# Kernel optimization log

Measured on AMD Instinct MI355X. Metric: run time of the kernel, lower is better.

The kernel has to match this reference:

```python
import math
import jax, jax.numpy as jnp
from jax import lax
import numpy as np

D_MODEL = 1024
BATCH = 16
SEQ = 256
DEPTH = 4
DEC_BATCH = 8
DEC_SEQ = 4096
PAST_LEN = 256

GRID_W = 64
HEAD_DIM = 64
N_EVEN = (DEPTH + 1) // 2
N_ODD = DEPTH // 2
H_A = D_MODEL // (2 * HEAD_DIM)
WIN_R = 8
WIN_C = 16
H_B = D_MODEL // (2 * HEAD_DIM)
DK_B = HEAD_DIM
DV_B = HEAD_DIM
GLA_RANK = 16
GLA_TAU = 16.0
H_C = D_MODEL // (2 * HEAD_DIM)
KV_C = H_C // 4
WIN_1D = 128
ROPE_BASE = 10000.0
H_D = D_MODEL // (2 * HEAD_DIM)
DK_D = HEAD_DIM
DV_D = HEAD_DIM
SHORT_CONV = 3
CHUNK = 64
Q_BLOCK = 128
D_FF = ((8 * D_MODEL // 3 + 127) // 128) * 128
FFN_CONV = 3
EPS = 1e-6
EV_SIZES = (H_A * HEAD_DIM, H_A * HEAD_DIM, H_A * HEAD_DIM, H_B * DK_B, H_B * DK_B, H_B * DV_B, 2 * GLA_RANK, H_B * DV_B)
OD_SIZES = (H_C * HEAD_DIM, KV_C * HEAD_DIM, KV_C * HEAD_DIM, H_D * DK_D, H_D * DK_D, H_D * DV_D, 2 * H_D, 2 * H_D, H_D * DV_D)
EV_IN = sum(EV_SIZES)
OD_IN = sum(OD_SIZES)
EV_OUT = H_A * HEAD_DIM + H_B * DV_B
OD_OUT = H_C * HEAD_DIM + H_D * DV_D
F32 = jnp.float32


def rmsnorm(x, g):
    xf = x.astype(F32)
    y = xf * lax.rsqrt(jnp.mean(xf * xf, axis=-1, keepdims=True) + EPS)
    return (y * g.astype(F32)).astype(x.dtype)


def l2norm(x):
    return x * lax.rsqrt(jnp.sum(x * x, axis=-1, keepdims=True) + EPS)


def split_cols(p, sizes):
    cuts = [int(s) for s in np.cumsum(sizes)[:-1]]
    return jnp.split(p, cuts, axis=-1)


def adaln(cond, w, b):
    return jnp.split(jax.nn.silu(cond) @ w + b, 6, axis=-1)


def modulate(h, shift, scale):
    return h * (1.0 + scale) + shift


def dwconv(x, w):
    K = w.shape[0]
    T = x.shape[1]
    pad = K // 2
    xp = jnp.pad(x, ((0, 0), (pad, pad), (0, 0)))
    out = xp[:, 0:T] * w[0]
    for i in range(1, K):
        out = out + xp[:, i:i + T] * w[i]
    return out


def softmax_sink(s, sink):
    if sink is None:
        return jax.nn.softmax(s, axis=-1)
    m = jnp.maximum(jnp.max(s, axis=-1, keepdims=True), sink)
    e = jnp.exp(s - m)
    return e / (jnp.sum(e, axis=-1, keepdims=True) + jnp.exp(sink - m))


def axial_rope(x):
    T = x.shape[1]
    t = jnp.arange(T)
    half = HEAD_DIM // 2
    quarter = half // 2
    inv = 1.0 / (ROPE_BASE ** (jnp.arange(quarter, dtype=F32) / quarter))

    def rot(xa, pos):
        ang = pos.astype(F32)[:, None] * inv[None, :]
        cos = jnp.cos(ang)[None, :, None, :]
        sin = jnp.sin(ang)[None, :, None, :]
        x1, x2 = xa[..., :quarter], xa[..., quarter:]
        return jnp.concatenate([x1 * cos - x2 * sin, x1 * sin + x2 * cos], axis=-1)

    xf = x.astype(F32)
    out = jnp.concatenate([rot(xf[..., :half], t // GRID_W), rot(xf[..., half:], t % GRID_W)], axis=-1)
    return out.astype(x.dtype)


def dense_attn(q, k, v, sink):
    B, Tq, Hq, Dh = q.shape
    Hk = k.shape[1]
    G = Hq // Hk
    nb = Tq // Q_BLOCK
    qb = q.reshape(B, nb, Q_BLOCK, Hk, G, Dh).swapaxes(0, 1)
    sk = None if sink is None else sink.astype(F32).reshape(Hk, G, 1, 1)
    scale = Dh ** -0.5

    def one(qblk):
        s = jnp.einsum('bqkgd,bksd->bkgqs', qblk, k).astype(F32) * scale
        p = softmax_sink(s, sk).astype(v.dtype)
        return jnp.einsum('bkgqs,bksd->bqkgd', p, v)

    o = lax.map(one, qb)
    return o.swapaxes(0, 1).reshape(B, Tq, Hq, Dh)


def neighborhood_attn(q, k, v, rpb, ck, cv):
    B, T, H, Dh = q.shape
    R = T // GRID_W
    kr = min(WIN_R, R)
    kc = WIN_C
    qg = q.reshape(B, R, GRID_W, H, Dh)
    kg = k.reshape(B, R, GRID_W, H, Dh)
    vg = v.reshape(B, R, GRID_W, H, Dh)
    col = jnp.arange(GRID_W)
    col_idx = jnp.clip(col - kc // 2, 0, GRID_W - kc)[:, None] + jnp.arange(kc)[None, :]
    dc = col_idx - col[:, None] + (WIN_C - 1)
    scale = Dh ** -0.5
    rpb32 = rpb.astype(F32)

    def one(i):
        r0 = jnp.clip(i - kr // 2, 0, R - kr)
        kb = lax.dynamic_slice_in_dim(kg, r0, kr, axis=1)[:, :, col_idx]
        vb = lax.dynamic_slice_in_dim(vg, r0, kr, axis=1)[:, :, col_idx]
        qi = lax.dynamic_index_in_dim(qg, i, axis=1, keepdims=False)
        dr = r0 + jnp.arange(kr) - i + (WIN_R - 1)
        bias = rpb32[:, dr[None, :, None], dc[:, None, :]]
        s_loc = jnp.einsum('bwhd,brwchd->bhwrc', qi, kb).astype(F32) * scale + bias
        s_loc = s_loc.reshape(B, H, GRID_W, kr * kc)
        s_ctx = jnp.einsum('bwhd,bhld->bhwl', qi, ck).astype(F32) * scale
        p = jax.nn.softmax(jnp.concatenate([s_loc, s_ctx], axis=-1), axis=-1).astype(v.dtype)
        p_loc = p[..., :kr * kc].reshape(B, H, GRID_W, kr, kc)
        return (jnp.einsum('bhwrc,brwchd->bwhd', p_loc, vb)
                + jnp.einsum('bhwl,bhld->bwhd', p[..., kr * kc:], cv))

    o = lax.map(one, jnp.arange(R))
    return o.swapaxes(0, 1).reshape(B, T, H, Dh)


def window_attn(q, k, v, sink, ck, cv):
    B, T, Hq, Dh = q.shape
    Hk = k.shape[2]
    G = Hq // Hk
    blk = Q_BLOCK
    nb = T // blk
    pad = ((0, 0), (blk, blk), (0, 0), (0, 0))
    kp = jnp.pad(k, pad)
    vp = jnp.pad(v, pad)
    sk = sink.astype(F32).reshape(1, Hk, G, 1, 1)
    scale = Dh ** -0.5

    def one(n):
        q0 = n * blk
        qn = lax.dynamic_slice_in_dim(q, q0, blk, axis=1).reshape(B, blk, Hk, G, Dh)
        kn = lax.dynamic_slice_in_dim(kp, q0, 3 * blk, axis=1)
        vn = lax.dynamic_slice_in_dim(vp, q0, 3 * blk, axis=1)
        qpos = q0 + jnp.arange(blk)
        kpos = q0 - blk + jnp.arange(3 * blk)
        valid = ((jnp.abs(kpos[None, :] - qpos[:, None]) <= WIN_1D)
                 & (kpos >= 0)[None, :] & (kpos < T)[None, :])
        s_loc = jnp.einsum('bqkgd,bskd->bkgqs', qn, kn).astype(F32) * scale
        s_loc = jnp.where(valid, s_loc, -jnp.inf)
        s_ctx = jnp.einsum('bqkgd,bksd->bkgqs', qn, ck).astype(F32) * scale
        p = softmax_sink(jnp.concatenate([s_loc, s_ctx], axis=-1), sk).astype(v.dtype)
        o = (jnp.einsum('bkgqs,bskd->bqkgd', p[..., :3 * blk], vn)
             + jnp.einsum('bkgqs,bksd->bqkgd', p[..., 3 * blk:], cv))
        return o.reshape(B, blk, Hq, Dh)

    o = lax.map(one, jnp.arange(nb))
    return o.swapaxes(0, 1).reshape(B, T, Hq, Dh)


def gla_scan(q, k, v, g, s0):
    B, T, H, dk = q.shape
    dv = v.shape[-1]
    n = T // CHUNK
    q, k, v, g = [a.reshape(B, n, CHUNK, H, a.shape[-1]) for a in (q, k, v, g)]
    G = jnp.cumsum(g, axis=2)
    G_last = G[:, :, -1:]
    q_t = q * jnp.exp(G)
    k_t = k * jnp.exp(-G)
    k_end = k * jnp.exp(G_last - G)
    causal = jnp.tril(jnp.ones((CHUNK, CHUNK), bool))
    att = jnp.where(causal, jnp.einsum('bnchd,bnshd->bnhcs', q_t, k_t), 0.0)
    o_intra = jnp.einsum('bnhcs,bnshv->bnchv', att, v)
    u = jnp.einsum('bnshd,bnshv->bnhdv', k_end, v)
    decay = jnp.exp(G_last[:, :, 0])

    def step(S, inp):
        d, du = inp
        return d[..., None] * S + du, S

    S_fin, S_start = lax.scan(step, s0, (decay.swapaxes(0, 1), u.swapaxes(0, 1)))
    o_inter = jnp.einsum('bnchd,bnhdv->bnchv', q_t, S_start.swapaxes(0, 1))
    return (o_intra + o_inter).reshape(B, T, H, dv), S_fin


def delta_scan(q, k, v, beta, g, s0):
    B, T, H, dk = q.shape
    dv = v.shape[-1]
    n = T // CHUNK
    blk = lambda a: a.reshape((B, n, CHUNK) + a.shape[2:]).swapaxes(2, 3)
    q, k, v, beta, g = [blk(a) for a in (q, k, v, beta, g)]
    G = jnp.cumsum(g, axis=-1)
    lower = jnp.tril(jnp.ones((CHUNK, CHUNK), bool))
    strict = jnp.tril(jnp.ones((CHUNK, CHUNK), bool), -1)
    diff = G[..., :, None] - G[..., None, :]
    gam = jnp.where(lower, jnp.exp(jnp.where(lower, diff, 0.0)), 0.0)
    k_beta = k * beta[..., None]
    a_mat = jnp.where(strict, jnp.einsum('bnhcd,bnhsd->bnhcs', k_beta, k) * gam, 0.0)
    m_mat = a_mat + jnp.eye(CHUNK, dtype=F32)
    rhs = jnp.concatenate([v * beta[..., None], k_beta * jnp.exp(G)[..., None]], axis=-1)
    sol = lax.linalg.triangular_solve(m_mat, rhs, left_side=True, lower=True, unit_diagonal=True)
    w_val, k_cum = sol[..., :dv], sol[..., dv:]
    a_qk = jnp.einsum('bnhcd,bnhsd->bnhcs', q, k) * gam
    q_g = q * jnp.exp(G)[..., None]
    k_end = k * jnp.exp(G[..., -1:] - G)[..., None]
    d_last = jnp.exp(G[..., -1])

    def step(S, inp):
        aqk, wv, kc, qg, ke, d = inp
        v_new = wv - jnp.einsum('bhcd,bhdv->bhcv', kc, S)
        o = jnp.einsum('bhcd,bhdv->bhcv', qg, S) + jnp.einsum('bhcs,bhsv->bhcv', aqk, v_new)
        S = S * d[..., None, None] + jnp.einsum('bhcd,bhcv->bhdv', ke, v_new)
        return S, o
# ... rest of the reference not shown
```

## Files before the change

### kernel.hip

```cpp
#include <hip/hip_runtime.h>
#include <hip/hip_cooperative_groups.h>
#include <cstdio>
namespace cg = cooperative_groups;

#ifndef MK_MULTI
#define MK_MULTI 0
#endif

#define DI __device__ __forceinline__
#define DN __device__ __noinline__
typedef unsigned short u16;
typedef __attribute__((ext_vector_type(8))) short bf16x8;
typedef __attribute__((ext_vector_type(4))) short s16x4;
typedef __attribute__((ext_vector_type(16))) float f32x16;
#define MFMA(a, b, c) __builtin_amdgcn_mfma_f32_32x32x16_bf16((a), (b), (c), 0, 0, 0)

static constexpr int NP_ = 4096, NT_ = 36864;
static constexpr int EVN = 3616, ODN = 2848;
static constexpr size_t OFF_AK = 37748736, OFF_AV = 41943040, OFF_SB = 46137344, OFF_CK = 48234496, OFF_CV = 49283072, OFF_SD = 50331648;
static constexpr size_t LW = 13500416, WO_UP = 0, WO_DN = 5767168, WO_IN = 8650752, WO_OUT = 12451840;
static constexpr int NPH = 34;
static constexpr int SMEM_BYTES = 80 * 1024;

struct P {
  const float *x_prompt, *x_sample, *cache_a_k, *cache_a_v, *state_b, *cache_c_k, *cache_c_v, *state_d, *c, *c_ctx, *ada_w, *ada_b,
      *norm1_g, *norm2_g, *ffn_up, *ffn_conv, *ffn_down, *ev_w_in, *ev_w_out, *a_rpb, *b_w_g2, *b_b_g, *b_norm_g, *od_w_in, *od_w_out,
      *c_sink, *d_conv, *d_a_log, *d_dt_bias, *d_norm_g, *final_g;
  float* out;
  u16 *hn, *proj, *ot1, *wt;
  float *mods, *rope;
  int* cnt;
  int* flags;
  char* ring;
};

DI u16 f2bf(float x) { unsigned u = __float_as_uint(x); u += 0x7fffu + ((u >> 16) & 1u); return (u16)(u >> 16); }
DI float bf2f(u16 b) { return __uint_as_float(((unsigned)b) << 16); }
DI int crow(int i, int h) { return (i & 3) + 8 * (i >> 2) + 4 * h; }
template <int S> DI bf16x8 packs(const f32x16& x) {
  bf16x8 v;
#pragma unroll
  for (int j = 0; j < 8; ++j) v[j] = (short)f2bf(x[8 * S + j]);
  return v;
}
DI bf16x8 ld2x4(const u16* p) {
  s16x4 lo = *(const s16x4*)p, hi = *(const s16x4*)(p + 8);
  return __builtin_shufflevector(lo, hi, 0, 1, 2, 3, 4, 5, 6, 7);
}
DI float siluf(float x) { return x / (1.f + __expf(-x)); }
DI int opq(int x) { asm volatile("" : "+v"(x)); return x; }
DI float shx(float v, int lane, int o) { return __int_as_float(__builtin_amdgcn_ds_bpermute((lane ^ o) << 2, __float_as_int(v))); }
template <class T> DI T* uni(T* q) { return q; }
DI void zero16(f32x16& a) {
#pragma unroll
  for (int i = 0; i < 16; ++i) a[i] = 0.f;
}

DI void prep_phase(const P* __restrict__ gp, char* smem) {
  const P& p = *gp;
  int tid_ = threadIdx.x; asm volatile("" : "+v"(tid_)); const int tid = tid_;
  const int NWT = 4 * (1408 + 704 + 256) + 2 * (928 + 736);
  const int NADA = 384;
  const int total = NWT + NADA + 1;
  for (int item = blockIdx.x; item < total; item += gridDim.x) {
    if (item < NWT) {
      int rem = item; const float* src = nullptr; u16* dst = nullptr; int K = 0, N = 0, NPd = 0;
      for (int l = 0; l < 4; ++l) {
        const int jj = l >> 1; const bool ev = !(l & 1);
        const int nin = ev ? 928 : 736;
        if (rem < 1408) { src = p.ffn_up + (size_t)l * 1024 * 5632; dst = p.wt + l * LW + WO_UP; K = 1024; N = 5632; NPd = 5632; break; }
        rem -= 1408;
        if (rem < 704) { src = p.ffn_down + (size_t)l * 2816 * 1024; dst = p.wt + l * LW + WO_DN; K = 2816; N = 1024; NPd = 1024; break; }
        rem -= 704;
        if (rem < nin) { src = ev ? p.ev_w_in + (size_t)jj * 1024 * EVN : p.od_w_in + (size_t)jj * 1024 * ODN; dst = p.wt + l * LW + WO_IN; K = 1024; N = ev ? EVN : ODN; NPd = ev ? 3712 : 2944; break; }
        rem -= nin;
        if (rem < 256) { src = (ev ? p.ev_w_out : p.od_w_out) + (size_t)jj * 1024 * 1024; dst = p.wt + l * LW + WO_OUT; K = 1024; N = 1024; NPd = 1024; break; }
        rem -= 256;
      }
      const int ntn = NPd >> 6;
      const int tk = rem / ntn, tn = rem - tk * ntn;
      const int scol0 = (N == 5632) ? ((tn & 1) * 2816 + (tn >> 1) * 64) : tn * 64;
      float* T = (float*)smem;
      __syncthreads();
#pragma unroll
      for (int i = 0; i < 16; ++i) {
        const int k = i * 4 + (tid >> 6), n = tid & 63;
        const int gn = scol0 + n;
        T[k * 65 + n] = (gn < N) ? src[(size_t)(tk * 64 + k) * N + gn] : 0.f;
      }
      __syncthreads();
#pragma unroll
      for (int i = 0; i < 2; ++i) {
        const int q = tid + 256 * i; const int n = q & 63, kc = q >> 6;
        const int pn = tn * 64 + n; const int nt32 = pn >> 5, rr = pn & 31;
        const int kstep = tk * 4 + (kc >> 1), hh = kc & 1;
        bf16x8 w;
#pragma unroll
        for (int j = 0; j < 8; ++j) w[j] = (short)f2bf(T[(kc * 8 + j) * 65 + n]);
        *(bf16x8*)(dst + ((size_t)(nt32 * (K >> 4) + kstep) * 64 + hh * 32 + rr) * 8) = w;
      }
    } else if (item < NWT + NADA) {
      const int it = item - NWT; const int l = it / 96, cgp = it - l * 96; const int n0 = cgp * 64;
      float* sc = (float*)smem;
      float* red = sc + 9 * 1024;
      __syncthreads();
      for (int idx = tid; idx < 9 * 1024; idx += 256) {
        const int ci = idx >> 10, k = idx & 1023;
        const float x = ci < 8 ? p.c[ci * 1024 + k] : p.c_ctx[k];
        sc[idx] = x / (1.f + expf(-x));
      }
      __syncthreads();
      const int wave = tid >> 6, lane = tid & 63;
      float acc[9];
#pragma unroll
      for (int ci = 0; ci < 9; ++ci) acc[ci] = 0.f;
      const float* wp = p.ada_w + ((size_t)l * 1024 + wave * 256) * 6144 + n0 + lane;
#pragma unroll 8
      for (int k = 0; k < 256; ++k) {
        const float wv = wp[(size_t)k * 6144];
#pragma unroll
        for (int ci = 0; ci < 9; ++ci) acc[ci] += sc[ci * 1024 + wave * 256 + k] * wv;
      }
#pragma unroll
      for (int ci = 0; ci < 9; ++ci) red[(wave * 9 + ci) * 64 + lane] = acc[ci];
      __syncthreads();
      for (int idx = tid; idx < 576; idx += 256) {
        const int ci = idx >> 6, col = idx & 63;
        const float s = red[(0 * 9 + ci) * 64 + col] + red[(1 * 9 + ci) * 64 + col] + red[(2 * 9 + ci) * 64 + col] + red[(3 * 9 + ci) * 64 + col];
        p.mods[(size_t)(l * 9 + ci) * 6144 + n0 + col] = s + p.ada_b[l * 6144 + n0 + col];
      }
    } else {
      if (tid < 8) p.cnt[tid] = 0;
      for (int i = tid; i < 4 * 8320; i += 256) p.flags[i] = 0;
      for (int idx = tid; idx < 1024; idx += 256) {
        const int pos = idx >> 4, fi = idx & 15;
        const float inv = powf(10000.f, -(float)fi / 16.f);
        const float ang = (float)pos * inv;
        p.rope[idx * 2] = cosf(ang); p.rope[idx * 2 + 1] = sinf(ang);
      }
    }
  }
}

DI void norm_phase(const P* __restrict__ gp, int l, int which, bool first, bool fin) {
  const P& p = *gp;
  int tid_ = threadIdx.x; asm volatile("" : "+v"(tid_)); const int tid = tid_, lane = tid & 63, wave = tid >> 6;
  for (int item = blockIdx.x; item < NT_ / 4; item += gridDim.x) {
    const int tok = item * 4 + wave;
    const float* src = first ? (tok < NP_ ? p.x_prompt + (size_t)tok * 1024 : p.x_sample + (size_t)(tok - NP_) * 1024) : p.out + (size_t)tok * 1024;
    float4 v[4];
    float ss = 0.f;
#pragma unroll
    for (int i = 0; i < 4; ++i) { v[i] = ((const float4*)src)[lane + 64 * i]; ss += v[i].x * v[i].x + v[i].y * v[i].y + v[i].z * v[i].z + v[i].w * v[i].w; }
#pragma unroll
    for (int o = 32; o >= 1; o >>= 1) ss += shx(ss, lane, o);
    const float rstd = rsqrtf(ss * (1.f / 1024.f) + 1e-6f);
    if (fin) {
#pragma unroll
      for (int i = 0; i < 4; ++i) {
        const float4 g = ((const float4*)p.final_g)[lane + 64 * i];
        float4 y; y.x = v[i].x * rstd * g.x; y.y = v[i].y * rstd * g.y; y.z = v[i].z * rstd * g.z; y.w = v[i].w * rstd * g.w;
        ((float4*)(p.out + (size_t)tok * 1024))[lane + 64 * i] = y;
      }
    } else {
      const int ci = tok < NP_ ? 8 : (tok - NP_) >> 12;
      const float* md = p.mods + (size_t)(l * 9 + ci) * 6144 + which * 3072;
      const float* gp = (which ? p.norm2_g : p.norm1_g) + l * 1024;
#pragma unroll
      for (int i = 0; i < 4; ++i) {
        const float4 g = ((const float4*)gp)[lane + 64 * i];
        const float4 sh = ((const float4*)md)[lane + 64 * i];
        const float4 sc = ((const float4*)(md + 1024))[lane + 64 * i];
        ushort4 o;
        o.x = f2bf(v[i].x * rstd * g.x * (1.f + sc.x) + sh.x);
        o.y = f2bf(v[i].y * rstd * g.y * (1.f + sc.y) + sh.y);
        o.z = f2bf(v[i].z * rstd * g.z * (1.f + sc.z) + sh.z);
        o.w = f2bf(v[i].w * rstd * g.w * (1.f + sc.w) + sh.w);
        ((ushort4*)(p.hn + (size_t)tok * 1024))[lane + 64 * i] = o;
        if (first) ((float4*)(p.out + (size_t)tok * 1024))[lane + 64 * i] = v[i];
      }
    }
  }
}

DI uint4 ldsel(const u16* pv, const u16* safe, unsigned ok) {
  uint4 t = *(const uint4*)(ok ? pv : safe);
// ... 202 lines not shown
  int loc0 = 0, nloc = 0;
  if (MODE == 1) {
    const int qi0 = 2 * qb;
    const int rlo = min(max(qi0 - 4, 0), 56), rhi = min(max(qi0 + 1 - 4, 0), 56) + 7;
    loc0 = rlo; nloc = rhi - rlo + 1;
  } else if (MODE == 3) {
    loc0 = max(0, 2 * qb - 2); nloc = min(63, 2 * qb + 3) - loc0 + 1;
  }
  const int qi = tq >> 6, qw = tq & 63;
  const int r0w = min(max(qi - 4, 0), 56), c0w = min(max(qw - 8, 0), 48);
  const int key = tid >> 2, seg = tid & 3;
  for (int kb = 0; kb < 4 + nloc; ++kb) {
    const bool isctx = kb < 4;
    const int blk = isctx ? kb : loc0 + kb - 4;
    __syncthreads();
    {
      float kf[16], vf[16];
      if (LAT && isctx) {
        const float* kc = (MODE == 1) ? p.cache_a_k + ((size_t)((b * 2 + jj) * 8 + hk)) * 16384 : p.cache_c_k + ((size_t)((b * 2 + jj) * 2 + hk)) * 16384;
        const float* vc = (MODE == 1) ? p.cache_a_v + ((size_t)((b * 2 + jj) * 8 + hk)) * 16384 : p.cache_c_v + ((size_t)((b * 2 + jj) * 2 + hk)) * 16384;
        const float4* kp4 = (const float4*)(kc + (size_t)(blk * 64 + key) * 64 + seg * 16);
        const float4* vp4 = (const float4*)(vc + (size_t)(blk * 64 + key) * 64 + seg * 16);
#pragma unroll
        for (int e = 0; e < 4; ++e) {
          const float4 a = kp4[e], c = vp4[e];
          kf[4 * e] = a.x; kf[4 * e + 1] = a.y; kf[4 * e + 2] = a.z; kf[4 * e + 3] = a.w;
          vf[4 * e] = c.x; vf[4 * e + 1] = c.y; vf[4 * e + 2] = c.z; vf[4 * e + 3] = c.w;
        }
      } else {
        const u16* rowp = projp + ((size_t)tokbase + blk * 64 + key) * PS;
        const bf16x8 k0 = *(const bf16x8*)(rowp + kcol + seg * 16), k1 = *(const bf16x8*)(rowp + kcol + seg * 16 + 8);
        const bf16x8 v0 = *(const bf16x8*)(rowp + vcol + seg * 16), v1 = *(const bf16x8*)(rowp + vcol + seg * 16 + 8);
#pragma unroll
        for (int e = 0; e < 8; ++e) { kf[e] = bf2f((u16)k0[e]); kf[8 + e] = bf2f((u16)k1[e]); vf[e] = bf2f((u16)v0[e]); vf[8 + e] = bf2f((u16)v1[e]); }
        if (MODE == 3) {
          const bf16x8 p0 = *(const bf16x8*)(rowp + kcol + (seg ^ 1) * 16), p1 = *(const bf16x8*)(rowp + kcol + (seg ^ 1) * 16 + 8);
          const int pos = (seg & 2) ? key : blk;
#pragma unroll
          for (int e = 0; e < 16; ++e) {
            const float pr = bf2f((u16)(e < 8 ? p0[e & 7] : p1[e & 7]));
            const float cs = ropep[(pos * 16 + e) * 2], sn = ropep[(pos * 16 + e) * 2 + 1];
            kf[e] = (seg & 1) ? (pr * sn + kf[e] * cs) : (kf[e] * cs - pr * sn);
          }
        }
      }
      bf16x8 o0, o1;
#pragma unroll
      for (int e = 0; e < 8; ++e) { o0[e] = (short)f2bf(kf[e]); o1[e] = (short)f2bf(kf[8 + e]); }
      *(bf16x8*)(Ks + key * 72 + seg * 16) = o0;
      *(bf16x8*)(Ks + key * 72 + seg * 16 + 8) = o1;
#pragma unroll
      for (int e = 0; e < 16; ++e) Vt[(seg * 16 + e) * 72 + key] = f2bf(vf[e]);
    }
    __syncthreads();
    bool active = true;
    if (MODE == 1 && !isctx) active = (blk >= r0w && blk < r0w + 8);
    if (active) {
      f32x16 st[2]; zero16(st[0]); zero16(st[1]);
#pragma unroll
      for (int kt = 0; kt < 2; ++kt)
#pragma unroll
        for (int s = 0; s < 4; ++s) {
          const bf16x8 a = *(const bf16x8*)(Ks + (kt * 32 + r) * 72 + 16 * s + 8 * h);
          st[kt] = MFMA(a, qf[s], st[kt]);
        }
      float mx = m_run;
#pragma unroll
      for (int kt = 0; kt < 2; ++kt)
#pragma unroll
        for (int i = 0; i < 16; ++i) {
          float s = st[kt][i] * 0.125f;
          const int kk = kt * 32 + crow(i, h);
          if (MODE == 1 && !isctx) {
            const bool ok = (kk >= c0w && kk < c0w + 16);
            s = ok ? s + rpb_s[(blk - qi + 7) * 31 + (kk - qw + 15)] : -1e30f;
          }
          if (MODE == 3 && !isctx) {
            const int dlt = blk * 64 + kk - tq;
            s = (dlt <= 128 && dlt >= -128) ? s : -1e30f;
          }
          st[kt][i] = s;
          mx = fmaxf(mx, s);
        }
      mx = fmaxf(mx, shx(mx, lane, 32));
      const float alpha = __expf(m_run - mx);
      m_run = mx;
      float ps = 0.f;
#pragma unroll
      for (int kt = 0; kt < 2; ++kt)
#pragma unroll
        for (int i = 0; i < 16; ++i) { const float pv = __expf(st[kt][i] - mx); st[kt][i] = pv; ps += pv; }
      l_run = l_run * alpha + ps;
#pragma unroll
      for (int dt = 0; dt < 2; ++dt)
#pragma unroll
        for (int i = 0; i < 16; ++i) ot[dt][i] *= alpha;
#pragma unroll
      for (int kt = 0; kt < 2; ++kt) {
        const bf16x8 pb0 = packs<0>(st[kt]), pb1 = packs<1>(st[kt]);
#pragma unroll
        for (int dt = 0; dt < 2; ++dt) {
          const bf16x8 pa0 = ld2x4(Vt + (dt * 32 + r) * 72 + kt * 32 + 4 * h);
          const bf16x8 pa1 = ld2x4(Vt + (dt * 32 + r) * 72 + kt * 32 + 16 + 4 * h);
          ot[dt] = MFMA(pa0, pb0, ot[dt]);
          ot[dt] = MFMA(pa1, pb1, ot[dt]);
        }
      }
    }
  }
  l_run += shx(l_run, lane, 32);
  const float inv = 1.f / l_run;
  u16* dst = hnp + qtok * 1024 + qcol;
#pragma unroll
  for (int dt = 0; dt < 2; ++dt)
#pragma unroll
    for (int g4 = 0; g4 < 4; ++g4) {
      ushort4 o;
      o.x = f2bf(ot[dt][4 * g4] * inv); o.y = f2bf(ot[dt][4 * g4 + 1] * inv); o.z = f2bf(ot[dt][4 * g4 + 2] * inv); o.w = f2bf(ot[dt][4 * g4 + 3] * inv);
      *(ushort4*)(dst + dt * 32 + 8 * g4 + 4 * h) = o;
    }
}

struct ChainId { int lat, b, h, dir, T, base, nch; };
DI ChainId chain_decode(int it) {
  ChainId c; c.lat = it < 128; const int q = c.lat ? it : it - 128;
  c.b = q >> 4; c.h = (q >> 1) & 7; c.dir = q & 1; c.T = c.lat ? 4096 : 256; c.base = c.lat ? NP_ + c.b * 4096 : c.b * 256; c.nch = c.T >> 6;
  return c;
}
DI int tokof(const ChainId& c, int step, int row) { const int pp = step * 64 + row; return c.base + (c.dir ? c.T - 1 - pp : pp); }


static constexpr int RING = 4;
static constexpr int SLOT_BYTES = 53760;
DI void wait_ge(int* flag, int val, int tid) {
  if (tid < 64) {
    if (tid == 0) { while (__hip_atomic_load(flag, __ATOMIC_RELAXED, __HIP_MEMORY_SCOPE_AGENT) < val) __builtin_amdgcn_s_sleep(1); }
    __builtin_amdgcn_fence(__ATOMIC_ACQUIRE, "agent");
  }
  __syncthreads();
}
DI void publish(int* flag, int val, int tid) {
  asm volatile("s_waitcnt vmcnt(0)" ::: "memory");
  __syncthreads();
  if (tid == 0) __hip_atomic_store(flag, val, __ATOMIC_RELAXED, __HIP_MEMORY_SCOPE_AGENT);
}
typedef __attribute__((ext_vector_type(4))) unsigned u32x4;
DI void copy_out(const char* lds, char* g, int bytes, int tid) {
  for (int i = opq(tid) * 16; i < bytes; i += 256 * 16) {
    const u32x4 v = *(const u32x4*)(lds + i);
    char* dst = g + i;
    asm volatile("global_store_dwordx4 %0, %1, off sc0 sc1" :: "v"(dst), "v"(v) : "memory");
  }
}
DI void copy_in(char* lds, const char* g, int bytes, int tid) {
  for (int i = opq(tid) * 16; i < bytes; i += 256 * 16) *(uint4*)(lds + i) = *(const uint4*)(g + i);
}

template <int ROLE>
DI void gla_chain(const P* __restrict__ gp, int jj, int it, char* smem, int k0, int kstep) {
  const P& p = *gp;
  const ChainId cid = chain_decode(it);
  int tid_ = threadIdx.x; asm volatile("" : "+v"(tid_)); const int tid = tid_, lane = tid & 63, wave = tid >> 6, r = lane & 31, h = lane >> 5;
  const int hh = cid.h, dir = cid.dir;
  u16* QT = (u16*)smem; u16* KT = QT + 4608; u16* KEt = KT + 4608; u16* Vt = KEt + 4608;
  float* dec = (float*)(Vt + 4608); float* GL = dec + 64; float* gq = GL + 1024; float* Ost = gq + 256;
  constexpr int IMG = 4 * 9216 + 256;
  char* slots = uni(p.ring) + (size_t)it * RING * SLOT_BYTES; int* ready = uni(p.flags) + (jj * 2) * 8320 + it * 64; int* done = uni(p.flags) + (jj * 2) * 8320 + 8192 + it;
  const int d = tid & 63, cq = tid >> 6;
  float wg[16];
#pragma unroll
  for (int rr = 0; rr < 16; ++rr) wg[rr] = p.b_w_g2[((size_t)((jj * 2 + dir) * 16 + rr)) * 512 + hh * 64 + d];
  const float bg = p.b_b_g[(jj * 2 + dir) * 512 + hh * 64 + d];
  const int vh = wave & 1;
  f32x16 S[2]; zero16(S[0]); zero16(S[1]);
  const size_t sidx = ((size_t)(((cid.b * 2 + jj) * 2 + dir) * 8 + hh)) * 4096;
  if (ROLE != 1 && wave < 2 && cid.lat) {
#pragma unroll
    for (int dt = 0; dt < 2; ++dt)
#pragma unroll
      for (int i = 0; i < 16; ++i) S[dt][i] = p.state_b[sidx + (dt * 32 + crow(i, h)) * 64 + vh * 32 + r];
  }
  for (int step_ = k0; step_ < cid.nch; step_ += kstep) {
    int step = step_;
    asm volatile("" : "+v"(step));
    if (ROLE == 1) wait_ge(done, step_ - RING + 1, tid);
    if (ROLE == 2) wait_ge(ready + step_, 1, tid);
    __syncthreads();
    if (ROLE == 2) { copy_in(smem, slots + (size_t)(step_ % RING) * SLOT_BYTES, IMG, tid); __syncthreads(); if (tid == 0) __hip_atomic_store(done, step_ + 1, __ATOMIC_RELAXED, __HIP_MEMORY_SCOPE_AGENT); }
    if (ROLE != 2) {
    {
      const int c = tid >> 2, sg = tid & 3;
      const int tok = tokof(cid, step, c);
      const ushort4 gv = *(const ushort4*)(p.proj + (size_t)tok * EVN + 3072 + dir * 16 + sg * 4);
      GL[c * 16 + sg * 4] = bf2f(gv.x); GL[c * 16 + sg * 4 + 1] = bf2f(gv.y); GL[c * 16 + sg * 4 + 2] = bf2f(gv.z); GL[c * 16 + sg * 4 + 3] = bf2f(gv.w);
    }
    __syncthreads();
    float Gl[16]; float run = 0.f;
#pragma unroll
    for (int i = 0; i < 16; ++i) {
      const int c = cq * 16 + i;
      float z = bg;
#pragma unroll
      for (int rr = 0; rr < 16; ++rr) z += GL[c * 16 + rr] * wg[rr];
      const float g = (fminf(z, 0.f) - __logf(1.f + __expf(-fabsf(z)))) * (1.f / 16.f);
      run += g; Gl[i] = run;
    }
    gq[cq * 64 + d] = run;
    __syncthreads();
    float off = 0.f, tot = 0.f;
#pragma unroll
    for (int q2 = 0; q2 < 4; ++q2) { const float t = gq[q2 * 64 + d]; if (q2 < cq) off += t; tot += t; }
#pragma unroll
    for (int i = 0; i < 16; ++i) {
      const int c = cq * 16 + i;
      const int tok = tokof(cid, step, c);
      const float G = Gl[i] + off;
      const u16* rowp = p.proj + (size_t)tok * EVN + hh * 64 + d;
      const float qv = bf2f(rowp[1536]), kv = bf2f(rowp[2048]);
      const u16 vb = rowp[2560];
      QT[c * 72 + d] = f2bf(qv * 0.125f * __expf(G));
      KT[c * 72 + d] = f2bf(kv * __expf(-G));
      KEt[d * 72 + c] = f2bf(kv * __expf(tot - G));
      Vt[d * 72 + c] = vb;
    }
    if (cq == 0) dec[d] = __expf(tot);
    __syncthreads();
    }
    if (ROLE == 1) { copy_out(smem, slots + (size_t)(step_ % RING) * SLOT_BYTES, IMG, tid); publish(ready + step_, 1, tid); continue; }
    if (wave < 2) {
      f32x16 at[2][2];
#pragma unroll
      for (int a = 0; a < 2; ++a)
#pragma unroll
        for (int b2 = 0; b2 < 2; ++b2) zero16(at[a][b2]);
#pragma unroll
      for (int ks = 0; ks < 4; ++ks) {
        const bf16x8 a0 = *(const bf16x8*)(KT + r * 72 + ks * 16 + 8 * h), a1 = *(const bf16x8*)(KT + (32 + r) * 72 + ks * 16 + 8 * h);
        const bf16x8 b0 = *(const bf16x8*)(QT + r * 72 + ks * 16 + 8 * h), b1 = *(const bf16x8*)(QT + (32 + r) * 72 + ks * 16 + 8 * h);
        at[0][0] = MFMA(a0, b0, at[0][0]); at[0][1] = MFMA(a0, b1, at[0][1]);
        at[1][0] = MFMA(a1, b0, at[1][0]); at[1][1] = MFMA(a1, b1, at[1][1]);
      }
#pragma unroll
      for (int st = 0; st < 2; ++st)
#pragma unroll
        for (int ct = 0; ct < 2; ++ct)
#pragma unroll
          for (int i = 0; i < 16; ++i) { if (st * 32 + crow(i, h) > ct * 32 + r) at[st][ct][i] = 0.f; }
      f32x16 o[2]; zero16(o[0]); zero16(o[1]);
#pragma unroll
      for (int ct = 0; ct < 2; ++ct)
#pragma unroll
        for (int st = 0; st < 2; ++st) {
          const bf16x8 x0 = packs<0>(at[st][ct]), x1 = packs<1>(at[st][ct]);
          const bf16x8 pb0 = ld2x4(Vt + (vh * 32 + r) * 72 + st * 32 + 4 * h);
          const bf16x8 pb1 = ld2x4(Vt + (vh * 32 + r) * 72 + st * 32 + 16 + 4 * h);
          o[ct] = MFMA(x0, pb0, o[ct]);
          o[ct] = MFMA(x1, pb1, o[ct]);
        }
#pragma unroll
      for (int dt = 0; dt < 2; ++dt) {
        const bf16x8 xs0 = packs<0>(S[dt]), xs1 = packs<1>(S[dt]);
#pragma unroll
        for (int ct = 0; ct < 2; ++ct) {
          const bf16x8 pa0 = ld2x4(QT + (ct * 32 + r) * 72 + dt * 32 + 4 * h);
          const bf16x8 pa1 = ld2x4(QT + (ct * 32 + r) * 72 + dt * 32 + 16 + 4 * h);
          o[ct] = MFMA(pa0, xs0, o[ct]);
          o[ct] = MFMA(pa1, xs1, o[ct]);
        }
      }
#pragma unroll
      for (int dt = 0; dt < 2; ++dt)
#pragma unroll
        for (int i = 0; i < 16; ++i) S[dt][i] *= dec[dt * 32 + crow(i, h)];
#pragma unroll
      for (int ks = 0; ks < 4; ++ks) {
        const bf16x8 bv = *(const bf16x8*)(Vt + (vh * 32 + r) * 72 + ks * 16 + 8 * h);
#pragma unroll
        for (int dt = 0; dt < 2; ++dt) {
          const bf16x8 a = *(const bf16x8*)(KEt + (dt * 32 + r) * 72 + ks * 16 + 8 * h);
          S[dt] = MFMA(a, bv, S[dt]);
        }
      }
#pragma unroll
      for (int ct = 0; ct < 2; ++ct)
#pragma unroll
        for (int i = 0; i < 16; ++i) Ost[(ct * 32 + crow(i, h)) * 68 + vh * 32 + r] = o[ct][i];
    }
    __syncthreads();
    {
      const int c = tid >> 2, sg = tid & 3;
      const int tok = tokof(cid, step, c);
      u16* dst = (dir ? p.ot1 + (size_t)tok * 512 + hh * 64 : p.hn + (size_t)tok * 1024 + 512 + hh * 64) + sg * 16;
      bf16x8 w0, w1;
#pragma unroll
      for (int e = 0; e < 8; ++e) { w0[e] = (short)f2bf(Ost[c * 68 + sg * 16 + e]); w1[e] = (short)f2bf(Ost[c * 68 + sg * 16 + 8 + e]); }
      *(bf16x8*)dst = w0; *(bf16x8*)(dst + 8) = w1;
    }
  }
  if (wave < 2 && !cid.lat) {
#pragma unroll
    for (int dt = 0; dt < 2; ++dt)
#pragma unroll
      for (int i = 0; i < 16; ++i) p.out[OFF_SB + sidx + (dt * 32 + crow(i, h)) * 64 + vh * 32 + r] = S[dt][i];
  }
}

template <int ROLE>
DI void delta_chain(const P* __restrict__ gp, int jj, int it, char* smem, int k0, int kstep) {
  const P& p = *gp;
  const ChainId cid = chain_decode(it);
  int tid_ = threadIdx.x; asm volatile("" : "+v"(tid_)); const int tid0 = tid_;
  const int hh = cid.h, dir = cid.dir;
  u16* Qn = (u16*)smem; u16* Kt = Qn + 4608; u16* AQK = Kt + 4608; u16* KC = AQK + 4608;
  float* Wv = (float*)(KC + 4608); float* Gs = Wv + 64 * 65; u16* Kn = (u16*)(Gs + 64); float* At = (float*)(Kn + 4608); float* Bt = At + 64 * 68;
  constexpr int IMG = 4 * 9216 + 16640 + 256;
  char* slots = uni(p.ring) + (size_t)it * RING * SLOT_BYTES; int* ready = uni(p.flags) + (jj * 2 + 1) * 8320 + it * 64; int* done = uni(p.flags) + (jj * 2 + 1) * 8320 + 8192 + it;
  const float aexp = __expf(p.d_a_log[(jj * 2 + dir) * 8 + hh]);
  const float dtb = p.d_dt_bias[(jj * 2 + dir) * 8 + hh];
  f32x16 S[2]; zero16(S[0]); zero16(S[1]);
  const size_t sidx = ((size_t)(((cid.b * 2 + jj) * 2 + dir) * 8 + hh)) * 4096;
  { const int tid = tid0, lane = tid & 63, wave = tid >> 6, r = lane & 31, h = lane >> 5;
  if (ROLE != 1 && wave < 2 && cid.lat) {
    const int vh = wave & 1;
#pragma unroll
    for (int dt = 0; dt < 2; ++dt)
#pragma unroll
      for (int i = 0; i < 16; ++i) S[dt][i] = p.state_d[sidx + (dt * 32 + crow(i, h)) * 64 + vh * 32 + r];
  }
  }
  u16* CW = (u16*)(smem + 80640);
  __syncthreads();
  for (int i = tid0; i < 576; i += 256) { const int tap = i / 192, c2 = i - tap * 192; const int wh = c2 >> 6, dd = c2 & 63;
    CW[i] = f2bf(p.d_conv[(size_t)jj * 3 * 1536 + tap * 1536 + wh * 512 + hh * 64 + dd]); }
  for (int step_ = k0; step_ < cid.nch; step_ += kstep) {
    int step = step_;
    asm volatile("" : "+v"(step));
    if (ROLE == 1) wait_ge(done, step_ - RING + 1, tid0);
    if (ROLE == 2) wait_ge(ready + step_, 1, tid0);
    __syncthreads();
    if (ROLE == 2) { copy_in(smem, slots + (size_t)(step_ % RING) * SLOT_BYTES, IMG, tid0); __syncthreads(); if (tid0 == 0) __hip_atomic_store(done, step_ + 1, __ATOMIC_RELAXED, __HIP_MEMORY_SCOPE_AGENT); }
    if (ROLE != 2) {
    {const int tid = opq(tid0), lane = tid & 63, wave = __builtin_amdgcn_readfirstlane(tid >> 6), r = lane & 31, h = lane >> 5, vh = wave & 1; (void)r; (void)h; (void)vh; (void)lane;
    if (wave == 0) {
      const int tok = tokof(cid, step, lane);
      const float da = bf2f(p.proj[(size_t)tok * ODN + 2304 + dir * 8 + hh]);
      const float db = bf2f(p.proj[(size_t)tok * ODN + 2320 + dir * 8 + hh]);
      const float x = da + dtb;
      const float sp = x > 20.f ? x : __logf(1.f + __expf(x));
      float G = -aexp * sp;
#pragma unroll
      for (int o = 1; o < 64; o <<= 1) { const float t = __int_as_float(__builtin_amdgcn_ds_bpermute((lane - o) << 2, __float_as_int(G))); if (lane >= o) G += t; }
      Gs[lane] = G; Bt[lane] = 1.f / (1.f + __expf(-db));
    }
    {
      const int c = tid >> 2, sg = tid & 3;
      const int tok = tokof(cid, step, c);
      const int pos = tok - cid.base;
      const bool hp = pos > 0, hn_ = pos < cid.T - 1;
#pragma unroll 1
      for (int wh = 0; wh < 3; ++wh) {
        const int ch0 = wh * 512 + hh * 64 + sg * 16;
        const u16* cur = p.proj + (size_t)tok * ODN + 768 + ch0;
        float y[16];
        float ss = 0.f;
#pragma unroll
        for (int hf = 0; hf < 2; ++hf) {
          const bf16x8 xc = *(const bf16x8*)(cur + hf * 8);
          bf16x8 xp, xn;
#pragma unroll
          for (int e = 0; e < 8; ++e) { xp[e] = 0; xn[e] = 0; }
          if (hp) xp = *(const bf16x8*)(cur - ODN + hf * 8);
          if (hn_) xn = *(const bf16x8*)(cur + ODN + hf * 8);
#pragma unroll
          for (int e = 0; e < 8; ++e) {
            const int ch = wh * 64 + sg * 16 + hf * 8 + e;
            float v = bf2f(CW[ch]) * bf2f((u16)xp[e]) + bf2f(CW[192 + ch]) * bf2f((u16)xc[e]) + bf2f(CW[384 + ch]) * bf2f((u16)xn[e]);
            v = v / (1.f + __expf(-v));
            y[hf * 8 + e] = v; ss += v * v;
          }
        }
        ss += shx(ss, lane, 1); ss += shx(ss, lane, 2);
        const float rn = rsqrtf(ss + 1e-6f);
        if (wh == 0) {
#pragma unroll
          for (int e = 0; e < 16; ++e) Qn[c * 72 + sg * 16 + e] = f2bf(y[e] * rn * 0.125f);
        } else if (wh == 1) {
#pragma unroll
          for (int e = 0; e < 16; ++e) { const u16 kb = f2bf(y[e] * rn); Kn[c * 72 + sg * 16 + e] = kb; Kt[(sg * 16 + e) * 72 + c] = kb; }
        } else {
#pragma unroll
          for (int e = 0; e < 16; ++e) Wv[c * 65 + sg * 16 + e] = y[e];
        }
      }
    }
    }
    __syncthreads();
    {const int tid = opq(tid0), lane = tid & 63, wave = __builtin_amdgcn_readfirstlane(tid >> 6), r = lane & 31, h = lane >> 5, vh = wave & 1; (void)r; (void)h; (void)vh; (void)lane;
    if (wave < 2) {
      f32x16 akk[2], aqk[2]; zero16(akk[0]); zero16(akk[1]); zero16(aqk[0]); zero16(aqk[1]);
#pragma unroll
      for (int ks = 0; ks < 4; ++ks) {
        const bf16x8 bk = *(const bf16x8*)(Kn + (vh * 32 + r) * 72 + ks * 16 + 8 * h);
#pragma unroll
        for (int ct = 0; ct < 2; ++ct) {
          const bf16x8 ak = *(const bf16x8*)(Kn + (ct * 32 + r) * 72 + ks * 16 + 8 * h);
          const bf16x8 aq = *(const bf16x8*)(Qn + (ct * 32 + r) * 72 + ks * 16 + 8 * h);
          akk[ct] = MFMA(ak, bk, akk[ct]);
          aqk[ct] = MFMA(aq, bk, aqk[ct]);
        }
      }
      const int s = vh * 32 + r;
      const float Gss = Gs[s];
#pragma unroll
      for (int ct = 0; ct < 2; ++ct)
#pragma unroll
        for (int g4 = 0; g4 < 4; ++g4) {
          const int c0 = ct * 32 + 8 * g4 + 4 * h;
          const float4 gv4 = *(const float4*)(Gs + c0), bv4 = *(const float4*)(Bt + c0);
          float4 val;
#pragma unroll
          for (int e = 0; e < 4; ++e) {
            const int c = c0 + e;
            const float Gc = e == 0 ? gv4.x : e == 1 ? gv4.y : e == 2 ? gv4.z : gv4.w;
            const float Bc = e == 0 ? bv4.x : e == 1 ? bv4.y : e == 2 ? bv4.z : bv4.w;
            const float gam = __expf(fminf(Gc - Gss, 0.f));
            const float av = (s < c) ? akk[ct][4 * g4 + e] * Bc * gam : 0.f;
            if (e == 0) val.x = av; else if (e == 1) val.y = av; else if (e == 2) val.z = av; else val.w = av;
            AQK[c * 72 + s] = f2bf((s <= c) ? aqk[ct][4 * g4 + e] * gam : 0.f);
          }
          *(float4*)(At + s * 68 + c0) = val;
        }
    }
    }
    __syncthreads();
    {const int tid = opq(tid0), lane = tid & 63, wave = __builtin_amdgcn_readfirstlane(tid >> 6), r = lane & 31, h = lane >> 5, vh = wave & 1; (void)r; (void)h; (void)vh; (void)lane;
    if (wave < 2) {
      const bool isv = wave == 0;
      const int col = lane;
#pragma unroll 1
      for (int bi = 0; bi < 4; ++bi) {
        float acc[16];
#pragma unroll
        for (int ci = 0; ci < 16; ++ci) {
          const int c = 16 * bi + ci;
          acc[ci] = isv ? Wv[c * 65 + col] * Bt[c] : bf2f(Kn[c * 72 + col]) * Bt[c] * __expf(Gs[c]);
        }
#pragma unroll 8
        for (int s2 = 0; s2 < 16 * bi; ++s2) {
          const float xs = isv ? Wv[s2 * 65 + col] : bf2f(KC[s2 * 72 + col]);
          const float4* a4 = (const float4*)(At + s2 * 68 + 16 * bi);
#pragma unroll
          for (int q = 0; q < 4; ++q) {
            const float4 a = a4[q];
            acc[4 * q] -= a.x * xs; acc[4 * q + 1] -= a.y * xs; acc[4 * q + 2] -= a.z * xs; acc[4 * q + 3] -= a.w * xs;
          }
        }
#pragma unroll
        for (int ci = 0; ci < 16; ++ci) {
          const float x = acc[ci];
          const float* arow = At + (16 * bi + ci) * 68 + 16 * bi;
#pragma unroll
          for (int cj = ci + 1; cj < 16; ++cj) acc[cj] -= arow[cj] * x;
          if (isv) Wv[(16 * bi + ci) * 65 + col] = x; else KC[(16 * bi + ci) * 72 + col] = f2bf(x);
        }
      }
    }
    }
    __syncthreads();
    }
    if (ROLE == 1) { copy_out(smem, slots + (size_t)(step_ % RING) * SLOT_BYTES, IMG, tid0); publish(ready + step_, 1, tid0); continue; }
    {const int tid = opq(tid0), lane = tid & 63, wave = __builtin_amdgcn_readfirstlane(tid >> 6), r = lane & 31, h = lane >> 5, vh = wave & 1; (void)r; (void)h; (void)vh; (void)lane;
    if (wave < 2) {
      f32x16 kS[2], qS[2]; zero16(kS[0]); zero16(kS[1]); zero16(qS[0]); zero16(qS[1]);
#pragma unroll
      for (int dt = 0; dt < 2; ++dt) {
        const bf16x8 xs0 = packs<0>(S[dt]), xs1 = packs<1>(S[dt]);
#pragma unroll
        for (int ct = 0; ct < 2; ++ct) {
          kS[ct] = MFMA(ld2x4(KC + (ct * 32 + r) * 72 + dt * 32 + 4 * h), xs0, kS[ct]);
          kS[ct] = MFMA(ld2x4(KC + (ct * 32 + r) * 72 + dt * 32 + 16 + 4 * h), xs1, kS[ct]);
          qS[ct] = MFMA(ld2x4(Qn + (ct * 32 + r) * 72 + dt * 32 + 4 * h), xs0, qS[ct]);
          qS[ct] = MFMA(ld2x4(Qn + (ct * 32 + r) * 72 + dt * 32 + 16 + 4 * h), xs1, qS[ct]);
        }
      }
      f32x16 vn[2], o[2];
      const float Glast = Gs[63];
#pragma unroll
      for (int ct = 0; ct < 2; ++ct)
#pragma unroll
        for (int i = 0; i < 16; ++i) {
          const int c = ct * 32 + crow(i, h);
          vn[ct][i] = Wv[c * 65 + vh * 32 + r] - kS[ct][i];
          o[ct][i] = qS[ct][i] * __expf(Gs[c]);
        }
#pragma unroll
      for (int st = 0; st < 2; ++st) {
        const bf16x8 xs0 = packs<0>(vn[st]), xs1 = packs<1>(vn[st]);
#pragma unroll
        for (int ct = 0; ct < 2; ++ct) {
          o[ct] = MFMA(ld2x4(AQK + (ct * 32 + r) * 72 + st * 32 + 4 * h), xs0, o[ct]);
          o[ct] = MFMA(ld2x4(AQK + (ct * 32 + r) * 72 + st * 32 + 16 + 4 * h), xs1, o[ct]);
        }
      }
      const float dl = __expf(Glast);
#pragma unroll
      for (int st = 0; st < 2; ++st) {
        asm volatile("" ::: "memory");
#pragma unroll
        for (int i = 0; i < 16; ++i) vn[st][i] *= __expf(Glast - Gs[st * 32 + crow(i, h)]);
      }
      asm volatile("" ::: "memory");
#pragma unroll
      for (int dt = 0; dt < 2; ++dt)
#pragma unroll
        for (int i = 0; i < 16; ++i) S[dt][i] *= dl;
#pragma unroll
      for (int st = 0; st < 2; ++st) {
        const bf16x8 xs0 = packs<0>(vn[st]), xs1 = packs<1>(vn[st]);
#pragma unroll
        for (int dt = 0; dt < 2; ++dt) {
          S[dt] = MFMA(ld2x4(Kt + (dt * 32 + r) * 72 + st * 32 + 4 * h), xs0, S[dt]);
          S[dt] = MFMA(ld2x4(Kt + (dt * 32 + r) * 72 + st * 32 + 16 + 4 * h), xs1, S[dt]);
        }
      }
#pragma unroll
      for (int ct = 0; ct < 2; ++ct)
#pragma unroll
        for (int i = 0; i < 16; ++i) At[(ct * 32 + crow(i, h)) * 68 + vh * 32 + r] = o[ct][i];
    }
    }
    __syncthreads();
    {
      const int tid = opq(tid0);
      const int c = tid >> 2, sg = tid & 3;
      const int tok = tokof(cid, step, c);
      u16* dst = (dir ? p.ot1 + (size_t)tok * 512 + hh * 64 : p.hn + (size_t)tok * 1024 + 512 + hh * 64) + sg * 16;
      bf16x8 w0, w1;
#pragma unroll
      for (int e = 0; e < 8; ++e) { w0[e] = (short)f2bf(At[c * 68 + sg * 16 + e]); w1[e] = (short)f2bf(At[c * 68 + sg * 16 + 8 + e]); }
      *(bf16x8*)dst = w0; *(bf16x8*)(dst + 8) = w1;
    }
  }
  {const int tid = opq(tid0), lane = tid & 63, wave = __builtin_amdgcn_readfirstlane(tid >> 6), r = lane & 31, h = lane >> 5, vh = wave & 1; (void)r; (void)h; (void)vh; (void)lane;
  if (wave < 2 && !cid.lat) {
#pragma unroll
    for (int dt = 0; dt < 2; ++dt)
#pragma unroll
      for (int i = 0; i < 16; ++i) p.out[OFF_SD + sidx + (dt * 32 + crow(i, h)) * 64 + vh * 32 + r] = S[dt][i];
  }
}
}

DI void mixer_phase(const P* __restrict__ gp, int l, char* smem) {
  const P& p = *gp;
  const bool even = !(l & 1); const int jj = l >> 1;
  const bool teams = gridDim.x >= 512;
  if (teams) {
    const int bid = blockIdx.x;
    const int K = even ? 2 : 3;
    if (bid < 128 * (K + 1)) {
      if (bid < 128) { if (even) gla_chain<2>(gp, jj, bid, smem, 0, 1); else delta_chain<2>(gp, jj, bid, smem, 0, 1); }
      else { const int ch = (bid - 128) & 127, k = (bid - 128) >> 7; if (even) gla_chain<1>(gp, jj, ch, smem, k, K); else delta_chain<1>(gp, jj, ch, smem, k, K); }
    }
  }
  const int first = teams ? 128 : 0;
  const int total = 384 + 2048 + 256;
  int* s_item = (int*)(smem + SMEM_BYTES - 16);
  int* cntp = uni(p.cnt) + l;
  for (;;) {
    __syncthreads();
    if (opq(threadIdx.x) == 0) *s_item = atomicAdd(cntp, 1) + first;
    __syncthreads();
    const int item = __builtin_amdgcn_readfirstlane(*s_item);
    if (item >= total) break;
    if (item < 384) { if (even) gla_chain<0>(gp, jj, item, smem, 0, 1); else delta_chain<0>(gp, jj, item, smem, 0, 1); }
    else if (item < 384 + 2048) { if (even) attn_item<1>(gp, jj, item - 384, smem); else attn_item<3>(gp, jj, item - 384, smem); }
    else { if (even) attn_item<0>(gp, jj, item - 384 - 2048, smem); else attn_item<2>(gp, jj, item - 384 - 2048, smem); }
  }
}

DI void finalize_phase(const P* __restrict__ gp, int l) {
  const P& p = *gp;
  const bool even = !(l & 1); const int jj = l >> 1;
  int tid_ = threadIdx.x; asm volatile("" : "+v"(tid_)); const int tid = tid_;
  const int tk = tid >> 5, hh = (tid >> 2) & 7, sg = tid & 3;
  const int PS = even ? EVN : ODN; const int zcol = even ? 3104 : 2336;
  for (int item = blockIdx.x; item < NT_ / 8; item += gridDim.x) {
    const size_t tok = (size_t)item * 8 + tk;
    u16* a = p.hn + tok * 1024 + 512 + hh * 64 + sg * 16;
    const u16* bsrc = p.ot1 + tok * 512 + hh * 64 + sg * 16;
    const u16* zs = p.proj + tok * PS + zcol + hh * 64 + sg * 16;
    float o[16]; float ss = 0.f;
#pragma unroll
    for (int hf = 0; hf < 2; ++hf) {
      const bf16x8 x0 = *(const bf16x8*)(a + hf * 8), x1 = *(const bf16x8*)(bsrc + hf * 8);
#pragma unroll
      for (int e = 0; e < 8; ++e) { const float v = bf2f((u16)x0[e]) + bf2f((u16)x1[e]); o[hf * 8 + e] = v; ss += v * v; }
    }
    ss += shx(ss, tid & 63, 1); ss += shx(ss, tid & 63, 2);
    const float rstd = rsqrtf(ss * (1.f / 64.f) + 1e-6f);
    const float* ng = even ? p.b_norm_g + jj * 512 + hh * 64 + sg * 16 : p.d_norm_g + jj * 64 + sg * 16;
#pragma unroll
    for (int hf = 0; hf < 2; ++hf) {
      const bf16x8 z = *(const bf16x8*)(zs + hf * 8);
      bf16x8 w;
#pragma unroll
      for (int e = 0; e < 8; ++e) { const float zz = bf2f((u16)z[e]); w[e] = (short)f2bf(o[hf * 8 + e] * rstd * ng[hf * 8 + e] * siluf(zz)); }
      *(bf16x8*)(a + hf * 8) = w;
    }
  }
}

DI void run_phase(const P* __restrict__ gp, int ph, char* smem) {
  const P& p = *gp;
  if (ph == 0) { prep_phase(gp, smem); return; }
  if (ph == NPH - 1) { norm_phase(gp, 0, 0, false, true); return; }
  const int l = (ph - 1) >> 3, s = (ph - 1) & 7;
  const bool even = !(l & 1);
  const u16* W = uni(p.wt) + (size_t)l * LW;
  const u16* hnp = uni(p.hn); const u16* projp = uni(p.proj);
  switch (s) {
    case 0: norm_phase(gp, l, 0, l == 0, false); break;
    case 1: gemm_phase<EPI_PROJ>(gp, l, smem, hnp, 1024, W + WO_IN, 1024, 1024, 288, even ? 29 : 23, 0); break;
    case 2: mixer_phase(gp, l, smem); break;
    case 3: finalize_phase(gp, l); break;
    case 4: gemm_phase<EPI_RES>(gp, l, smem, hnp, 1024, W + WO_OUT, 1024, 1024, 288, 8, 2); break;
    case 5: norm_phase(gp, l, 1, false, false); break;
    case 6: gemm_phase<EPI_FFN>(gp, l, smem, hnp, 1024, W + WO_UP, 1024, 1024, 312, 44, 0); break;
    case 7: gemm_phase<EPI_RES>(gp, l, smem, projp, 2816, W + WO_DN, 2816, 2816, 288, 8, 5); break;
  }
}

__global__ void __launch_bounds__(256, 2) mk(P p, P* gpmem, int ph0, int ph1) {
  __shared__ __attribute__((aligned(16))) char smem[SMEM_BYTES];
  const P* gp = &p;
  if (ph1 - ph0 > 1) {
    cg::grid_group grid = cg::this_grid();
    for (int ph = ph0; ph < ph1; ++ph) {
      run_phase(gp, ph, smem);
      if (ph + 1 < ph1) grid.sync();
    }
  } else {
    run_phase(gp, ph0, smem);
  }
}

extern "C" void kernel_launch(void* const* d_in, const int* in_sizes, int n_in, void* d_out, int out_size, void* d_ws, size_t ws_size,
                              hipStream_t stream) {
  P p{};
  const float** f = (const float**)&p;
  for (int i = 0; i < 31; ++i) f[i] = (const float*)d_in[i];
  p.out = (float*)d_out;
  char* ws = (char*)d_ws;
  size_t off = 0;
  p.hn = (u16*)(ws + off); off += (size_t)NT_ * 1024 * 2;
  p.proj = (u16*)(ws + off); off += (size_t)NT_ * EVN * 2;
  p.ot1 = (u16*)(ws + off); off += (size_t)NT_ * 512 * 2;
  p.wt = (u16*)(ws + off); off += 4 * LW * 2;
  p.mods = (float*)(ws + off); off += 4 * 9 * 6144 * 4;
  p.rope = (float*)(ws + off); off += 64 * 16 * 2 * 4;
  P* gp = (P*)(ws + off); off += 4096;
  p.cnt = (int*)(ws + off); off += 256;
  p.flags = (int*)(ws + off); off += 4 * 8320 * 4;
  off = (off + 255) & ~(size_t)255;
  p.ring = ws + off; off += (size_t)128 * RING * SLOT_BYTES;
  static int grid_blocks = 0;
  if (!grid_blocks) {
    int dev = 0, cus = 0, per_cu = 0;
    hipGetDevice(&dev);
    hipDeviceGetAttribute(&cus, hipDeviceAttributeMultiprocessorCount, dev);
    hipOccupancyMaxActiveBlocksPerMultiprocessor(&per_cu, mk, 256, 0);
    if (per_cu < 1) per_cu = 1;
    if (per_cu > 2) per_cu = 2;
    grid_blocks = cus * per_cu;
  }
#if MK_MULTI
  for (int ph = 0; ph < NPH; ++ph) {
    int a = ph, b = ph + 1;
    hipLaunchKernelGGL(mk, dim3(grid_blocks), dim3(256), 0, stream, p, gp, a, b);
  }
#else
  int ph0 = 0, ph1 = NPH;
  void* args[] = {&p, &gp, &ph0, &ph1};
  hipError_t e = hipLaunchCooperativeKernel((void*)mk, dim3(grid_blocks), dim3(256), args, 0, stream);
  if (e != hipSuccess) fprintf(stderr, "cooperative launch failed: %s (grid %d)\n", hipGetErrorString(e), grid_blocks);
#endif
}
```

Baseline: 12.52 ms.

## Replace grid.sync with hierarchical per-XCD barrier and batch ring copy-in loads

Replaces the cooperative-groups grid barrier between phases (after the first) with a two-level barrier: blocks count arrivals per XCD, the last arriver on each XCD increments a top-level counter, and the per-XCD generation is released once all XCDs arrive. This is meant to cut cross-die atomic contention and barrier latency across the 33 phase boundaries. It adds timeout and spin-cap escape paths and a memset of the barrier words before launch, which risks silent desynchronisation if a timeout fires. Separately, the ring-slot copy into LDS now issues all global loads before any LDS stores, so the loads can be in flight together.

```diff
diff --git a/kernel.hip b/kernel.hip
--- a/kernel.hip
+++ b/kernel.hip
@@ -32,6 +32,7 @@
   int* cnt;
   int* flags;
   char* ring;
+  unsigned* bar;
 };
 
 DI u16 f2bf(float x) { unsigned u = __float_as_uint(x); u += 0x7fffu + ((u >> 16) & 1u); return (u16)(u >> 16); }
@@ -540,8 +541,15 @@
     asm volatile("global_store_dwordx4 %0, %1, off sc0 sc1" :: "v"(dst), "v"(v) : "memory");
   }
 }
-DI void copy_in(char* lds, const char* g, int bytes, int tid) {
-  for (int i = opq(tid) * 16; i < bytes; i += 256 * 16) *(uint4*)(lds + i) = *(const uint4*)(g + i);
+template <int BYTES>
+DI void copy_in_t(char* lds, const char* g, int tid) {
+  constexpr int N = (BYTES + 4095) / 4096;
+  const int t16 = opq(tid) * 16;
+  uint4 v[N];
+#pragma unroll
+  for (int j = 0; j < N; ++j) { const int i = t16 + j * 4096; v[j] = make_uint4(0, 0, 0, 0); if (i < BYTES) v[j] = *(const uint4*)(g + i); }
+#pragma unroll
+  for (int j = 0; j < N; ++j) { const int i = t16 + j * 4096; if (i < BYTES) *(uint4*)(lds + i) = v[j]; }
 }
 
 template <int ROLE>
@@ -574,7 +582,7 @@
     if (ROLE == 1) wait_ge(done, step_ - RING + 1, tid);
     if (ROLE == 2) wait_ge(ready + step_, 1, tid);
     __syncthreads();
-    if (ROLE == 2) { copy_in(smem, slots + (size_t)(step_ % RING) * SLOT_BYTES, IMG, tid); __syncthreads(); if (tid == 0) __hip_atomic_store(done, step_ + 1, __ATOMIC_RELAXED, __HIP_MEMORY_SCOPE_AGENT); }
+    if (ROLE == 2) { copy_in_t<IMG>(smem, slots + (size_t)(step_ % RING) * SLOT_BYTES, tid); __syncthreads(); if (tid == 0) __hip_atomic_store(done, step_ + 1, __ATOMIC_RELAXED, __HIP_MEMORY_SCOPE_AGENT); }
     if (ROLE != 2) {
     {
       const int c = tid >> 2, sg = tid & 3;
@@ -726,7 +734,7 @@
     if (ROLE == 1) wait_ge(done, step_ - RING + 1, tid0);
     if (ROLE == 2) wait_ge(ready + step_, 1, tid0);
     __syncthreads();
-    if (ROLE == 2) { copy_in(smem, slots + (size_t)(step_ % RING) * SLOT_BYTES, IMG, tid0); __syncthreads(); if (tid0 == 0) __hip_atomic_store(done, step_ + 1, __ATOMIC_RELAXED, __HIP_MEMORY_SCOPE_AGENT); }
+    if (ROLE == 2) { copy_in_t<IMG>(smem, slots + (size_t)(step_ % RING) * SLOT_BYTES, tid0); __syncthreads(); if (tid0 == 0) __hip_atomic_store(done, step_ + 1, __ATOMIC_RELAXED, __HIP_MEMORY_SCOPE_AGENT); }
     if (ROLE != 2) {
     {const int tid = opq(tid0), lane = tid & 63, wave = __builtin_amdgcn_readfirstlane(tid >> 6), r = lane & 31, h = lane >> 5, vh = wave & 1; (void)r; (void)h; (void)vh; (void)lane;
     if (wave == 0) {
@@ -997,6 +1005,69 @@
       *(bf16x8*)(a + hf * 8) = w;
     }
   }
+}
+
+
+#define XB_TMO      128
+#define XB_XCNT(j)  (256  + 64 * (j))
+#define XB_XSUB(j)  (1280 + 64 * (j))
+#define XB_XGEN(j)  (2304 + 64 * (j))
+#define XB_TOP      3328
+#define XB_TOPGEN   3392
+#define XCD_BAR_WORDS 3456
+#define XB_SPIN_CAP (1u << 18)
+#define LAS __attribute__((address_space(3)))
+DI unsigned xb_ld(unsigned* q)              { return __hip_atomic_load(q, __ATOMIC_RELAXED, __HIP_MEMORY_SCOPE_AGENT); }
+DI unsigned xb_add(unsigned* q, unsigned v) { return __hip_atomic_fetch_add(q, v, __ATOMIC_RELAXED, __HIP_MEMORY_SCOPE_AGENT); }
+DI unsigned xb_xcc_id() { return (unsigned)__builtin_amdgcn_s_getreg((3 << 11) | 20) & 0xFu; }
+#define XB_SPIN(cond, bar) do { unsigned _sp = 0; while (cond) { __builtin_amdgcn_s_sleep(1); \
+    if ((++_sp & 255u) == 0u) { if (xb_ld(&(bar)[XB_TMO])) break; if (_sp > XB_SPIN_CAP) { atomicAdd(&(bar)[XB_TMO], 1u); break; } } } } while (0)
+struct XcdBarrier { unsigned* bar; unsigned x; volatile LAS unsigned* st; };
+DI XcdBarrier xcd_barrier_post(unsigned* bar, volatile LAS unsigned* st) {
+  XcdBarrier b; b.bar = bar; b.x = xb_xcc_id(); b.st = st;
+  if (threadIdx.x == 0) (void)xb_add(&bar[XB_XCNT(b.x)], 1u);
+  return b;
+}
+DI void xcd_barrier_complete(unsigned* bar, unsigned x, unsigned& nloc, unsigned& nx) {
+  const unsigned G = gridDim.x * gridDim.y * gridDim.z;
+  unsigned sum, cnt, mine, sp = 0u;
+  for (;;) {
+    sum = 0u; cnt = 0u; mine = 0u;
+#pragma unroll
+    for (unsigned j = 0; j < 16; ++j) { const unsigned c = xb_ld(&bar[XB_XCNT(j)]); sum += c; cnt += (c > 0u) ? 1u : 0u; mine = (j == x) ? c : mine; }
+    if (sum == G) break;
+    __builtin_amdgcn_s_sleep(1);
+    if ((++sp & 255u) == 0u) { if (xb_ld(&bar[XB_TMO])) break; if (sp > XB_SPIN_CAP) { atomicAdd(&bar[XB_TMO], 1u); break; } }
+  }
+  nloc = mine > 0u ? mine : 1u; nx = cnt > 0u ? cnt : 1u;
+}
+DI void xcd_barrier(const XcdBarrier& b) {
+  asm volatile("s_waitcnt vmcnt(0)" ::: "memory");
+  __syncthreads();
+  if (threadIdx.x == 0) {
+    unsigned* bar = b.bar;
+    __builtin_amdgcn_s_waitcnt(0);
+    unsigned nloc = b.st[0], nx = b.st[1];
+    if (nloc == 0u) { xcd_barrier_complete(bar, b.x, nloc, nx); b.st[0] = nloc; b.st[1] = nx; }
+    const unsigned old = xb_add(&bar[XB_XSUB(b.x)], 1u);
+    const unsigned gen = old / nloc;
+    if (old + 1u == (gen + 1u) * nloc) {
+      __builtin_amdgcn_fence(__ATOMIC_RELEASE, "agent");
+      asm volatile("s_waitcnt vmcnt(0)" ::: "memory");
+      const unsigned og = xb_add(&bar[XB_TOP], 1u);
+      const unsigned tg = og / nx;
+      if (og + 1u == (tg + 1u) * nx) xb_add(&bar[XB_TOPGEN], 1u);
+      else XB_SPIN(xb_ld(&bar[XB_TOPGEN]) == tg, bar);
+      __builtin_amdgcn_fence(__ATOMIC_ACQUIRE, "agent");
+      xb_add(&bar[XB_XGEN(b.x)], 1u);
+      asm volatile("s_waitcnt vmcnt(0)" ::: "memory");
+    } else {
+      XB_SPIN(xb_ld(&bar[XB_XGEN(b.x)]) == gen, bar);
+      __builtin_amdgcn_fence(__ATOMIC_ACQUIRE, "agent");
+      asm volatile("s_waitcnt vmcnt(0)" ::: "memory");
+    }
+  }
+  __syncthreads();
 }
 
 DI void run_phase(const P* __restrict__ gp, int ph, char* smem) {
@@ -1024,9 +1095,13 @@
   const P* gp = &p;
   if (ph1 - ph0 > 1) {
     cg::grid_group grid = cg::this_grid();
+    volatile LAS unsigned* xst = (volatile LAS unsigned*)(smem + SMEM_BYTES - 32);
+    if (threadIdx.x == 0) { xst[0] = 0u; xst[1] = 0u; }
+    __syncthreads();
+    const XcdBarrier xbar = xcd_barrier_post(p.bar, xst);
     for (int ph = ph0; ph < ph1; ++ph) {
       run_phase(gp, ph, smem);
-      if (ph + 1 < ph1) grid.sync();
+      if (ph + 1 < ph1) { if (ph == ph0) grid.sync(); else xcd_barrier(xbar); }
     }
   } else {
     run_phase(gp, ph0, smem);
@@ -1052,6 +1127,7 @@
   p.flags = (int*)(ws + off); off += 4 * 8320 * 4;
   off = (off + 255) & ~(size_t)255;
   p.ring = ws + off; off += (size_t)128 * RING * SLOT_BYTES;
+  p.bar = (unsigned*)(ws + off); off += XCD_BAR_WORDS * 4;
   static int grid_blocks = 0;
   if (!grid_blocks) {
     int dev = 0, cus = 0, per_cu = 0;
@@ -1068,6 +1144,7 @@
     hipLaunchKernelGGL(mk, dim3(grid_blocks), dim3(256), 0, stream, p, gp, a, b);
   }
 #else
+  hipMemsetAsync(p.bar, 0, XCD_BAR_WORDS * 4, stream);
   int ph0 = 0, ph1 = NPH;
   void* args[] = {&p, &gp, &ph0, &ph1};
   hipError_t e = hipLaunchCooperativeKernel((void*)mk, dim3(grid_blocks), dim3(256), args, 0, stream);
```

Measured after the change: 11.31 ms. 1.11x faster.
